# Optimization experiments

Hardware: AMD Instinct MI355X
Metric: run time of the kernel (lower is better)

The kernel has to match this reference:

```python
import math
import jax, jax.numpy as jnp
from jax import lax

D_MODEL = 1024
BATCH = 32
SEQ = 256
DEPTH = 2
DEC_BATCH = 8
DEC_SEQ = 1024
PAST_LEN = 256

GRID_W = 64
HEAD_DIM = 64
N_Q_HEADS = 8
N_KV_HEADS = 2
Q_PER_KV = N_Q_HEADS // N_KV_HEADS
ATTN_WIDTH = N_Q_HEADS * HEAD_DIM
KV_WIDTH = N_KV_HEADS * HEAD_DIM
FOURIER_WIDTH = D_MODEL // 4
FOURIER_GROUPS = 4
FOURIER_GROUP_DIM = FOURIER_WIDTH // FOURIER_GROUPS
HYENA_WIDTH = D_MODEL // 4
HYENA_ORDER = 2
HYENA_PROJ = (HYENA_ORDER + 1) * HYENA_WIDTH
SHORT_CONV = 3
HYENA_EMB_DIM = 33
HYENA_BANDS = (HYENA_EMB_DIM - 1) // 2
HYENA_FILTER_WIDTH = 64
HYENA_MIN_DECAY = 3.07
HYENA_MAX_DECAY = 15.35
MIX_WIDTH = FOURIER_WIDTH + HYENA_WIDTH + ATTN_WIDTH
IN_WIDTH = FOURIER_WIDTH + HYENA_PROJ + ATTN_WIDTH + 2 * KV_WIDTH
WINDOW = 128
BLOCK = 128
ROPE_BASE = 10000.0
D_FF = 2816
N_SUB = 3
RMS_EPS = 1e-6


F32 = jnp.float32


def rmsnorm(x, g):
    xf = x.astype(F32)
    y = xf * lax.rsqrt(jnp.mean(xf * xf, axis=-1, keepdims=True) + RMS_EPS)
    return (y * g.astype(F32)).astype(x.dtype)


def modulation(cvec, w, b):
    m = jax.nn.silu(cvec) @ w + b
    return m.reshape(m.shape[0], 1, N_SUB, 3, D_MODEL)


def swiglu(h, wg, wu, wd):
    return (jax.nn.silu(h @ wg) * (h @ wu)) @ wd


def fourier_mix(u):
    b, n, _ = u.shape
    uf = u.astype(F32).reshape(b, n, FOURIER_GROUPS, FOURIER_GROUP_DIM)
    y = jnp.fft.fft2(uf, axes=(1, 3), norm='ortho').real
    return y.reshape(b, n, FOURIER_WIDTH).astype(u.dtype)


def short_conv(x, w):
    n = x.shape[1]
    pad = SHORT_CONV // 2
    xp = jnp.pad(x, ((0, 0), (pad, pad), (0, 0)))
    return sum(xp[:, i:i + n] * w[i] for i in range(SHORT_CONV))


def hyena_filters(n, w1, b1, w2, b2, w3, freq, decay):
    d = jnp.arange(n, dtype=F32)
    t = jnp.linspace(0.0, 1.0, n, dtype=F32)[:, None]
    f = jnp.linspace(1e-4, HYENA_BANDS - 1, HYENA_BANDS, dtype=F32)
    ang = (2.0 * math.pi / n) * d[:, None] * f[None, :]
    feats = jnp.concatenate([t, jnp.cos(ang), -jnp.sin(ang)], axis=-1)
    fr = freq.astype(F32)
    h = jnp.sin(fr * (feats @ w1.astype(F32) + b1.astype(F32)))
    h = jnp.sin(fr * (h @ w2.astype(F32) + b2.astype(F32)))
    h = (h @ w3.astype(F32)).reshape(n, 2, HYENA_ORDER, HYENA_WIDTH)
    window = jnp.exp(-t[:, :, None] * jnp.abs(decay.astype(F32))[None])
    h = h * window[:, None]
    fwd, bwd = h[:, 0], h[:, 1]
    return jnp.concatenate([fwd, jnp.zeros_like(fwd[:1]), bwd[:0:-1]], axis=0)


def fft_long_conv(u, k, bias):
    n = u.shape[1]
    uf = jnp.fft.rfft(u.astype(F32), n=2 * n, axis=1)
    kf = jnp.fft.rfft(k, n=2 * n, axis=0)
    y = jnp.fft.irfft(uf * kf[None], n=2 * n, axis=1)[:, :n] / (2 * n)
    return (y + u.astype(F32) * bias.astype(F32)).astype(u.dtype)


def hyena_mix(u, conv_w, w1, b1, w2, b2, w3, freq, decay, bias):
    z = short_conv(u, conv_w)
    v, g1, g2 = jnp.split(z, HYENA_ORDER + 1, axis=-1)
    k = hyena_filters(u.shape[1], w1, b1, w2, b2, w3, freq, decay)
    z = g1 * fft_long_conv(v, k[:, 0], bias[0])
    return g2 * fft_long_conv(z, k[:, 1], bias[1])


def rope_half(x, ang):
    c = jnp.cos(ang)[None, :, None, :]
    s = jnp.sin(ang)[None, :, None, :]
    x1, x2 = jnp.split(x.astype(F32), 2, axis=-1)
    return jnp.concatenate([x1 * c - x2 * s, x2 * c + x1 * s], axis=-1)


def axial_rope(x):
    n = x.shape[1]
    rows = n // GRID_W
    row = jnp.repeat(jnp.arange(rows, dtype=F32), GRID_W)
    col = jnp.tile(jnp.arange(GRID_W, dtype=F32), rows)
    half = HEAD_DIM // 2
    inv = ROPE_BASE ** (-jnp.arange(0, half, 2, dtype=F32) / half)
    xr, xc = jnp.split(x, 2, axis=-1)
    out = jnp.concatenate([rope_half(xr, row[:, None] * inv[None]),
                           rope_half(xc, col[:, None] * inv[None])], axis=-1)
    return out.astype(x.dtype)


def latent_attention(q, k, v, ck, cv, sink):
    b, n = q.shape[:2]
    nb = n // BLOCK
    c_len = ck.shape[1]
    scale = HEAD_DIM ** -0.5
    qb = q.reshape(b, nb, BLOCK, N_KV_HEADS, Q_PER_KV, HEAD_DIM)
    pad = ((0, 0), (BLOCK, BLOCK), (0, 0), (0, 0))
    kb = jnp.pad(k, pad).reshape(b, nb + 2, BLOCK, N_KV_HEADS, HEAD_DIM)
    vb = jnp.pad(v, pad).reshape(b, nb + 2, BLOCK, N_KV_HEADS, HEAD_DIM)
    band = lambda t: jnp.concatenate([t[:, :-2], t[:, 1:-1], t[:, 2:]], axis=2)
    kband, vband = band(kb), band(vb)
    qi = jnp.arange(BLOCK)
    kj = jnp.arange(3 * BLOCK)
    blk = jnp.arange(nb)
    rel = kj[None, :] - BLOCK - qi[:, None]
    kpos = (blk[:, None] - 1) * BLOCK + kj[None, :]
    valid = (jnp.abs(rel) <= WINDOW)[None] & ((kpos >= 0) & (kpos < n))[:, None, :]
    s_loc = jnp.einsum('bnqhgd,bnshd->bnhgqs', qb, kband, preferred_element_type=F32) * scale
    s_loc = jnp.where(valid[None, :, None, None], s_loc, -jnp.inf)
    s_ctx = jnp.einsum('bnqhgd,bchd->bnhgqc', qb, ck, preferred_element_type=F32) * scale
    s_sink = jnp.broadcast_to(sink.astype(F32).reshape(N_KV_HEADS, Q_PER_KV)[None, None, :, :, None, None],
                              s_loc.shape[:-1] + (1,))
    p = jax.nn.softmax(jnp.concatenate([s_loc, s_ctx, s_sink], axis=-1), axis=-1)
    s_w = 3 * BLOCK
    o = (jnp.einsum('bnhgqs,bnshd->bnqhgd', p[..., :s_w].astype(v.dtype), vband)
         + jnp.einsum('bnhgqc,bchd->bnqhgd', p[..., s_w:s_w + c_len].astype(cv.dtype), cv))
    return o.reshape(b, n, ATTN_WIDTH)


def context_attention(q, k, v, sink):
    b, c_len = q.shape[:2]
    nq = c_len // BLOCK
    scale = HEAD_DIM ** -0.5
    qb = q.reshape(b, nq, BLOCK, N_KV_HEADS, Q_PER_KV, HEAD_DIM).transpose(1, 0, 2, 3, 4, 5)
    sink_col = sink.astype(F32).reshape(N_KV_HEADS, Q_PER_KV)

    def one_block(qblk):
        s = jnp.einsum('bqhgd,bchd->bhgqc', qblk, k, preferred_element_type=F32) * scale
        s_sink = jnp.broadcast_to(sink_col[None, :, :, None, None], s.shape[:-1] + (1,))
        p = jax.nn.softmax(jnp.concatenate([s, s_sink], axis=-1), axis=-1)[..., :c_len]
        return jnp.einsum('bhgqc,bchd->bqhgd', p.astype(v.dtype), v)

    o = lax.map(one_block, qb)
    return o.transpose(1, 0, 2, 3, 4, 5).reshape(b, c_len, ATTN_WIDTH)


def trunk_layer(x, m, latent, ctx_k, ctx_v, g, wg, wu, wd, w_in, w_out, conv_w,
                f_w1, f_b1, f_w2, f_b2, f_w3, f_freq, decay, hbias, sink):
    b, n, _ = x.shape
    h = rmsnorm(x, g[0]) * (1 + m[:, :, 0, 1]) + m[:, :, 0, 0]
    x = x + 0.5 * m[:, :, 0, 2] * rmsnorm(swiglu(h, wg[0], wu[0], wd[0]), g[1])
    h = rmsnorm(x, g[2]) * (1 + m[:, :, 1, 1]) + m[:, :, 1, 0]
    p = h @ w_in
    o1 = FOURIER_WIDTH
    o2 = o1 + HYENA_PROJ
    o3 = o2 + ATTN_WIDTH
    o4 = o3 + KV_WIDTH
    y_f = fourier_mix(p[..., :o1])
    y_h = hyena_mix(p[..., o1:o2], conv_w, f_w1, f_b1, f_w2, f_b2, f_w3, f_freq, decay, hbias)
    q = p[..., o2:o3].reshape(b, n, N_Q_HEADS, HEAD_DIM)
    k = p[..., o3:o4].reshape(b, n, N_KV_HEADS, HEAD_DIM)
    v = p[..., o4:].reshape(b, n, N_KV_HEADS, HEAD_DIM)
    if latent:
        y_a = latent_attention(axial_rope(q), axial_rope(k), v, ctx_k, ctx_v, sink)
    else:
        y_a = context_attention(q, k, v, sink)
    y = jnp.concatenate([y_f, y_h, y_a], axis=-1) @ w_out
    x = x + m[:, :, 1, 2] * rmsnorm(y, g[3])
    h = rmsnorm(x, g[4]) * (1 + m[:, :, 2, 1]) + m[:, :, 2, 0]
    x = x + 0.5 * m[:, :, 2, 2] * rmsnorm(swiglu(h, wg[1], wu[1], wd[1]), g[5])
    return x, k, v


def setup_inputs(seed: int = 0) -> dict:
    key = jax.random.key(seed)
    ks = jax.random.split(key, 24)
    nrm = lambda k, shape, s: jax.random.normal(k, shape, F32) * s
    kv_cache_shape = (DEC_BATCH, DEPTH, PAST_LEN, N_KV_HEADS, HEAD_DIM)
    return {
        'x_prompt': nrm(ks[0], (BATCH, SEQ, D_MODEL), 1.0),
        'x_sample': nrm(ks[1], (DEC_BATCH, DEC_SEQ, D_MODEL), 1.0),
        'cache_k': nrm(ks[2], kv_cache_shape, 1.0),
        'cache_v': nrm(ks[3], kv_cache_shape, 1.0),
        'c': nrm(ks[4], (DEC_BATCH, D_MODEL), 1.0),
        'c_ctx': nrm(ks[5], (D_MODEL,), 1.0),
        'w_mod': nrm(ks[6], (DEPTH, D_MODEL, 3 * N_SUB * D_MODEL), 0.5 * D_MODEL ** -0.5),
        'b_mod': nrm(ks[7], (DEPTH, 3 * N_SUB * D_MODEL), 0.02),
        'norm_g': 1.0 + nrm(ks[8], (DEPTH, 2 * N_SUB, D_MODEL), 0.05),
        'ffn_w_gate': nrm(ks[9], (DEPTH, 2, D_MODEL, D_FF), D_MODEL ** -0.5),
        'ffn_w_up': nrm(ks[10], (DEPTH, 2, D_MODEL, D_FF), D_MODEL ** -0.5),
        'ffn_w_down': nrm(ks[11], (DEPTH, 2, D_FF, D_MODEL), D_FF ** -0.5),
        'w_in': nrm(ks[12], (DEPTH, D_MODEL, IN_WIDTH), D_MODEL ** -0.5),
        'w_out': nrm(ks[13], (DEPTH, MIX_WIDTH, D_MODEL), MIX_WIDTH ** -0.5),
        'hyena_conv_w': nrm(ks[14], (DEPTH, SHORT_CONV, HYENA_PROJ), SHORT_CONV ** -0.5),
        'hyena_f_w1': nrm(ks[15], (DEPTH, HYENA_EMB_DIM, HYENA_FILTER_WIDTH), HYENA_EMB_DIM ** -0.5),
# ... rest of the reference not shown
```

## Files before the change

kernel.hip:

```cpp
#include <hip/hip_runtime.h>
#include <hip/hip_cooperative_groups.h>
#include <cstdio>
namespace cg = cooperative_groups;

#define LAS __attribute__((address_space(3)))
#ifndef DUP_PA
#define DUP_PA 1
#endif
#ifndef DUP_PB
#define DUP_PB 1
#endif
#ifndef DUP_PC
#define DUP_PC 1
#endif
#ifndef DUP_PD
#define DUP_PD 1
#endif
#ifndef DUP_HY
#define DUP_HY 1
#endif
#ifndef DUP_AT
#define DUP_AT 1
#endif
#ifndef DUP_GEMM
// ... 479 lines not shown
                    for (int e = 0; e < 4; ++e) part[(kg * 72 + cg * 4 + e) * 9 + i] = a[i][e];
            }
            __syncthreads();
            for (int i = tid; i < 72 * 9; i += NTHREADS) { const int c2 = i / 9, bc = i % 9; float s = 0.f;
#pragma unroll
                for (int g = 0; g < 28; ++g) s += part[(g * 72 + c2) * 9 + bc];
                ((float*)(ws + OFF_MOD))[((size_t)l * 9 + bc) * 9216 + j0 + c2] = s + p.in[7][l * 9216 + j0 + c2]; }
            __syncthreads();
        }
    }
    __syncthreads();
    {
        const int lane = tid & 63, wv = tid >> 6;
        float* h2s = lds;
        const int u0 = bid * 10; const int l = u0 / 1280;
        if (u0 < 2560) {
            const float* w1 = p.in[15] + l * 33 * 64; const float* b1 = p.in[16] + l * 64; const float* w2 = p.in[17] + l * 64 * 64; const float* b2 = p.in[18] + l * 64;
            const float* w3 = p.in[19] + (size_t)l * 64 * 1024; const float fr = p.in[20][l * 64 + lane];
            for (int q = wv; q < 10; q += 8) {
                const int rem = (u0 + q) % 1280; const int pass = rem >= 256; const int n = pass ? 1024 : 256; const int d = pass ? rem - 256 : rem;
                const float tt = (float)d / (float)(n - 1);
                float feat = 0.f;
                if (lane == 0) feat = tt;
                else if (lane < 33) { const int j = (lane - 1) & 15; const float fj = 1e-4f + (float)j * ((15.0f - 1e-4f) / 15.0f); const float ang = (PI2 / (float)n) * (float)d * fj;
                    feat = lane < 17 ? cosf(ang) : -sinf(ang); }
                float a1 = b1[lane];
#pragma unroll
                for (int i = 0; i < 33; ++i) a1 += __shfl(feat, i) * w1[i * 64 + lane];
                const float h1 = sinf(fr * a1);
                float a2 = b2[lane];
#pragma unroll
                for (int i = 0; i < 64; ++i) a2 += __shfl(h1, i) * w2[i * 64 + lane];
                h2s[lane * 12 + q] = sinf(fr * a2);
            }
            __syncthreads();
            float acc[2][10];
#pragma unroll
            for (int q = 0; q < 10; ++q) { acc[0][q] = 0.f; acc[1][q] = 0.f; }
#pragma unroll 8
            for (int i = 0; i < 64; ++i) {
                const float wa = w3[i * 1024 + tid], wb = w3[i * 1024 + 512 + tid];
                const f32x4 ha = *(const f32x4*)(h2s + i * 12), hb = *(const f32x4*)(h2s + i * 12 + 4); const float h8 = h2s[i * 12 + 8], h9 = h2s[i * 12 + 9];
                acc[0][0] += ha[0] * wa; acc[0][1] += ha[1] * wa; acc[0][2] += ha[2] * wa; acc[0][3] += ha[3] * wa; acc[0][4] += hb[0] * wa; acc[0][5] += hb[1] * wa; acc[0][6] += hb[2] * wa; acc[0][7] += hb[3] * wa; acc[0][8] += h8 * wa; acc[0][9] += h9 * wa;
                acc[1][0] += ha[0] * wb; acc[1][1] += ha[1] * wb; acc[1][2] += ha[2] * wb; acc[1][3] += ha[3] * wb; acc[1][4] += hb[0] * wb; acc[1][5] += hb[1] * wb; acc[1][6] += hb[2] * wb; acc[1][7] += hb[3] * wb; acc[1][8] += h8 * wb; acc[1][9] += h9 * wb;
            }
            const int ord = (tid >> 8) & 1, c = tid & 255;
            const float dec = fabsf(p.in[21][(l * 2 + ord) * 256 + c]);
            bf16_t* gl = (bf16_t*)(ws + OFF_FILT) + (size_t)l * G_L;
#pragma unroll
            for (int q = 0; q < 10; ++q) {
                const int rem = (u0 + q) % 1280; const int pass = rem >= 256; const int n = pass ? 1024 : 256; const int d = pass ? rem - 256 : rem;
                const float tt = (float)d / (float)(n - 1); const float win = expf(-tt * dec) / (float)(2 * n);
                bf16_t* g = gl + (pass ? G_CTX : 0) + ((size_t)ord * 256 + c) * (2 * n);
                g[n - 1 - d] = f2bf(acc[0][q] * win);
                g[d == 0 ? 2 * n - 1 : n - 1 + d] = d == 0 ? (bf16_t)0 : f2bf(acc[1][q] * win);
            }
        }
        __syncthreads();
    }
    __syncthreads();
    {
        bf16_t* FC = (bf16_t*)(ws + OFF_FC); bf16_t* FL = (bf16_t*)(ws + OFF_FL);
        const int gt = bid * NTHREADS + tid, gn = nb * NTHREADS;
        for (int i = gt; i < 256 * 512 + 1024 * 2048; i += gn) {
            int n, k, col; bf16_t* dst;
            if (i < 256 * 512) { n = 256; k = i >> 9; col = i & 511; dst = FC + i; } else { const int j = i - 256 * 512; n = 1024; k = j >> 11; col = j & 2047; dst = FL + j; }
            const int s = col >= n, t = col - s * n; const int ph = (k * t) & (n - 1);
            float sv, cv; sincosf(PI2 * (float)ph / (float)n, &sv, &cv);
            const float sc = rsqrtf(64.0f * (float)n);
            *dst = f2bf((s ? -sv : cv) * sc);
        }
        { bf16_t* CK = (bf16_t*)(ws + OFF_CKB); bf16_t* CV = (bf16_t*)(ws + OFF_CVT);
            for (int i = gt; i < 2 * 8 * 256 * 128; i += gn) {
                { const int c = i & 127, key = (i >> 7) & 255, b = (i >> 15) & 7, l = i >> 18;
                    CK[i] = f2bf(p.in[2][(((size_t)b * 2 + l) * 256 + key) * 128 + c]); }
                { const int key = i & 255, c = (i >> 8) & 127, b = (i >> 15) & 7, l = i >> 18;
                    CV[i] = f2bf(p.in[3][(((size_t)b * 2 + l) * 256 + key) * 128 + c]); }
            } }
        if (bid == 0) for (int i = tid; i < 64 * 16; i += NTHREADS) { const int pos = i >> 4, j = i & 15; const float inv = powf(10000.0f, -(float)(2 * j) / 32.0f);
            float sv, cv; sincosf((float)pos * inv, &sv, &cv); float* rp = (float*)(ws + OFF_ROPE); rp[2 * i] = cv; rp[2 * i + 1] = sv; }
    }
    __syncthreads();
}

template <int MODE>
__device__ void phase_row(const Params& p, int lpost, int spost, int lpre, int spre) {
    const int tid_ = opaque_tid(); const int lane = tid_ & 63, wv = tid_ >> 6;
    const float* mod = (const float*)(p.ws + OFF_MOD);
    const bf16_t* Y = (const bf16_t*)(p.ws + OFF_Y); const float* ssq = (const float*)(p.ws + OFF_SSQ);
    bf16_t* H = (bf16_t*)(p.ws + OFF_H);
    const float factor = (spost == 1) ? 1.0f : 0.5f;
    const int stride = gridDim.x * 8;
    for (int row0 = blockIdx.x * 8 + wv; row0 < NTOK; row0 += 2 * stride) {
        f32x4 x[2][4]; u32x2 yv[2][4]; f32x4 sq[2][4]; int bc[2]; bool ok[2];
#pragma unroll
        for (int q = 0; q < 2; ++q) {
            const int row = row0 + q * stride; ok[q] = row < NTOK; const int rw = ok[q] ? row : row0;
            bc[q] = rw < NCTX ? 0 : 1 + ((rw - NCTX) >> 10);
            if (MODE == 0) { const float* src = rw < NCTX ? p.in[0] + (size_t)rw * D : p.in[1] + (size_t)(rw - NCTX) * D;
#pragma unroll
                for (int j = 0; j < 4; ++j) x[q][j] = *(const f32x4*)(src + j * 256 + lane * 4); }
            else {
#pragma unroll
                for (int j = 0; j < 4; ++j) { x[q][j] = *(const f32x4*)(p.out + (size_t)rw * D + j * 256 + lane * 4); yv[q][j] = *(const u32x2*)(Y + (size_t)rw * D + j * 256 + lane * 4); }
                const f32x4* sp = (const f32x4*)(ssq + (size_t)rw * 16);
#pragma unroll
                for (int j = 0; j < 4; ++j) sq[q][j] = sp[j];
            }
        }
#pragma unroll
        for (int q = 0; q < 2; ++q) {
            const int row = row0 + q * stride;
            if (!ok[q]) continue;
            float* xr = p.out + (size_t)row * D;
            if (MODE != 0) {
                float tot = 0.f;
#pragma unroll
                for (int j = 0; j < 4; ++j) tot += (sq[q][j][0] + sq[q][j][1]) + (sq[q][j][2] + sq[q][j][3]);
                const float rstd = rsqrtf(tot * (1.0f / 1024.0f) + EPS) * factor;
                const float* gate = mod + ((size_t)lpost * 9 + bc[q]) * 9216 + spost * 3072 + 2048;
                const float* gp = p.in[8] + (lpost * 6 + 2 * spost + 1) * 1024;
#pragma unroll
                for (int j = 0; j < 4; ++j) { const int c = j * 256 + lane * 4;
                    const f32x4 gt = *(const f32x4*)(gate + c), gg = *(const f32x4*)(gp + c);
                    x[q][j][0] += gt[0] * gg[0] * rstd * __uint_as_float(yv[q][j].x << 16);
                    x[q][j][1] += gt[1] * gg[1] * rstd * __uint_as_float(yv[q][j].x & 0xFFFF0000u);
                    x[q][j][2] += gt[2] * gg[2] * rstd * __uint_as_float(yv[q][j].y << 16);
                    x[q][j][3] += gt[3] * gg[3] * rstd * __uint_as_float(yv[q][j].y & 0xFFFF0000u); }
            }
#pragma unroll
            for (int j = 0; j < 4; ++j) *(f32x4*)(xr + j * 256 + lane * 4) = x[q][j];
            if (MODE != 2) {
                float s = 0.f;
#pragma unroll
                for (int j = 0; j < 4; ++j) s += x[q][j][0] * x[q][j][0] + x[q][j][1] * x[q][j][1] + x[q][j][2] * x[q][j][2] + x[q][j][3] * x[q][j][3];
#pragma unroll
                for (int o = 32; o >= 1; o >>= 1) s += __shfl_xor(s, o);
                const float rs = rsqrtf(s * (1.0f / 1024.0f) + EPS);
                const float* mb = mod + ((size_t)lpre * 9 + bc[q]) * 9216 + spre * 3072;
                const float* gp = p.in[8] + (lpre * 6 + 2 * spre) * 1024;
#pragma unroll
                for (int j = 0; j < 4; ++j) { const int c = j * 256 + lane * 4;
                    const f32x4 sh = *(const f32x4*)(mb + c), scl = *(const f32x4*)(mb + 1024 + c), gg = *(const f32x4*)(gp + c);
                    f32x4 hh;
#pragma unroll
                    for (int e = 0; e < 4; ++e) hh[e] = x[q][j][e] * rs * gg[e] * (1.0f + scl[e]) + sh[e];
                    u32x2 w; w.x = pk_bf16(hh[0], hh[1]); w.y = pk_bf16(hh[2], hh[3]);
                    *(u32x2*)(H + (size_t)row * D + c) = w; }
            }
        }
    }
}

__device__ void attn_mfma(const Params& p, int l) {
    const int tid = opaque_tid(); const int lane = tid & 63, wv = tid >> 6, r = lane & 31, h = lane >> 5;
    const bf16_t* QB = (const bf16_t*)(p.ws + OFF_QB); const bf16_t* KB = (const bf16_t*)(p.ws + OFF_KB); const bf16_t* VT = (const bf16_t*)(p.ws + OFF_VB);
    const bf16_t* CK = (const bf16_t*)(p.ws + OFF_CKB); const bf16_t* CV = (const bf16_t*)(p.ws + OFF_CVT);
    bf16_t* YC = (bf16_t*)(p.ws + OFF_YCAT);
    const int g = wv & 3, qh = wv >> 2;
    for (int u = blockIdx.x; u < 512; u += gridDim.x) {
        const int pass = u < 256; const int v = u & 255;
        int b, kvh, qb, n, rowbase;
        if (!pass) { b = v >> 3; kvh = (v >> 2) & 1; qb = v & 3; n = 256; rowbase = b * 256; }
        else { b = v >> 5; kvh = (v >> 4) & 1; qb = v & 15; n = 1024; rowbase = NCTX + b * 1024; }
        const int head = kvh * 4 + g, q0w = qb * 64 + qh * 32;
        int klo = 0, khi = 256;
        if (pass) { klo = q0w - 128; if (klo < 0) klo = 0; khi = q0w + 160; if (khi > n) khi = n; }
        const int nA = (khi - klo) >> 5, nT = nA + (pass ? 8 : 0);
        const bf16_t* kA = KB + (size_t)(rowbase + klo) * 128 + kvh * 64;
        const bf16_t* vA = VT + (pass ? VT_LAT + (size_t)b * 128 * 1024 : (size_t)b * 128 * 256) + (size_t)kvh * 64 * n + klo;
        const bf16_t* kB = CK + ((size_t)(l * 8 + b) * 256) * 128 + kvh * 64;
        const bf16_t* vB = CV + ((size_t)(l * 8 + b) * 128 + kvh * 64) * 256;
        bf16x8 qf[4];
        { const bf16_t* qp = QB + (size_t)(rowbase + q0w + r) * 512 + head * 64 + 8 * h;
#pragma unroll
            for (int kk = 0; kk < 4; ++kk) qf[kk] = *(const bf16x8*)(qp + 16 * kk); }
        float m = p.in[23][l * 8 + head], lsum = 1.0f;
        f32x16 O0, O1;
#pragma unroll
        for (int i = 0; i < 16; ++i) { O0[i] = 0.f; O1[i] = 0.f; }
        bf16x8 kf[4];
        {
            const bf16_t* kp = (nA > 0 ? kA : kB) + (size_t)r * 128 + 8 * h;
#pragma unroll
            for (int kk = 0; kk < 4; ++kk) kf[kk] = *(const bf16x8*)(kp + 16 * kk);
        }
        for (int t = 0; t < nT; ++t) {
            const bool inA = t < nA;
            const bf16_t* vp = inA ? vA + (size_t)r * n + t * 32 + 4 * h : vB + (size_t)r * 256 + (t - nA) * 32 + 4 * h;
            const size_t vld = inA ? (size_t)n : (size_t)256;
            u32x2 vraw[2][2][2];
#pragma unroll
            for (int dt = 0; dt < 2; ++dt)
#pragma unroll
                for (int s = 0; s < 2; ++s)
#pragma unroll
                    for (int q = 0; q < 2; ++q) vraw[dt][s][q] = *(const u32x2*)(vp + (size_t)dt * 32 * vld + 16 * s + 8 * q);
            bf16x8 kn[4];
            { const int tn = (t + 1 < nT) ? t + 1 : t; const bool nInA = tn < nA;
                const bf16_t* kp = (nInA ? kA + (size_t)tn * 32 * 128 : kB + (size_t)(tn - nA) * 32 * 128) + (size_t)r * 128 + 8 * h;
#pragma unroll
                for (int kk = 0; kk < 4; ++kk) kn[kk] = *(const bf16x8*)(kp + 16 * kk); }
            f32x16 S;
#pragma unroll
            for (int i = 0; i < 16; ++i) S[i] = 0.f;
#pragma unroll
            for (int kk = 0; kk < 4; ++kk) S = __builtin_amdgcn_mfma_f32_32x32x16_bf16(kf[kk], qf[kk], S, 0, 0, 0);
            if (pass && inA) {
                const int dk = klo + t * 32 - q0w;
                if (dk <= -128 || dk >= 128) {
#pragma unroll
                    for (int i = 0; i < 16; ++i) { const int j = (i & 3) + 8 * (i >> 2) + 4 * h; int dd = dk + j - r; if (dd < 0) dd = -dd; if (dd > 128) S[i] = -1e30f; }
                }
            }
            float mx = S[0];
#pragma unroll
            for (int i = 1; i < 16; ++i) mx = fmaxf(mx, S[i]);
            mx = fmaxf(mx, __shfl_xor(mx, 32));
            const float mn = fmaxf(m, mx), corr = __expf(m - mn);
            m = mn;
            float rs = 0.f;
#pragma unroll
            for (int i = 0; i < 16; ++i) { S[i] = __expf(S[i] - mn); rs += S[i]; }
            rs += __shfl_xor(rs, 32);
            lsum = lsum * corr + rs;
#pragma unroll
            for (int i = 0; i < 16; ++i) { O0[i] *= corr; O1[i] *= corr; }
            bf16x8 pf[2];
#pragma unroll
            for (int s = 0; s < 2; ++s) { u32x4 w; w.x = pk_bf16(S[8 * s], S[8 * s + 1]); w.y = pk_bf16(S[8 * s + 2], S[8 * s + 3]); w.z = pk_bf16(S[8 * s + 4], S[8 * s + 5]); w.w = pk_bf16(S[8 * s + 6], S[8 * s + 7]);
                pf[s] = __builtin_bit_cast(bf16x8, w); }
#pragma unroll
            for (int s = 0; s < 2; ++s) {
                u32x4 a0; a0.x = vraw[0][s][0].x; a0.y = vraw[0][s][0].y; a0.z = vraw[0][s][1].x; a0.w = vraw[0][s][1].y;
                u32x4 a1; a1.x = vraw[1][s][0].x; a1.y = vraw[1][s][0].y; a1.z = vraw[1][s][1].x; a1.w = vraw[1][s][1].y;
                O0 = __builtin_amdgcn_mfma_f32_32x32x16_bf16(__builtin_bit_cast(bf16x8, a0), pf[s], O0, 0, 0, 0);
                O1 = __builtin_amdgcn_mfma_f32_32x32x16_bf16(__builtin_bit_cast(bf16x8, a1), pf[s], O1, 0, 0, 0);
            }
#pragma unroll
            for (int kk = 0; kk < 4; ++kk) kf[kk] = kn[kk];
        }
        const float inv = 1.0f / lsum;
        bf16_t* op = YC + (size_t)(rowbase + q0w + r) * 1024 + 512 + head * 64 + 4 * h;
#pragma unroll
        for (int gq = 0; gq < 4; ++gq) {
            u32x2 w0; w0.x = pk_bf16(O0[4 * gq] * inv, O0[4 * gq + 1] * inv); w0.y = pk_bf16(O0[4 * gq + 2] * inv, O0[4 * gq + 3] * inv);
            u32x2 w1; w1.x = pk_bf16(O1[4 * gq] * inv, O1[4 * gq + 1] * inv); w1.y = pk_bf16(O1[4 * gq + 2] * inv, O1[4 * gq + 3] * inv);
            *(u32x2*)(op + 8 * gq) = w0; *(u32x2*)(op + 32 + 8 * gq) = w1;
        }
    }
}


template <int NB  , int NBLK  >
__device__ __forceinline__ void hyena_unit(const Params& p, int l, int c, const bf16_t* __restrict__ HTp, int rowbase, const bf16_t* __restrict__ gb, LAS unsigned char* lds, int tid) {
    constexpr int n = 32 * NBLK, NI = 32 / NB, PAD = 32 * (NI - 1);
    constexpr int LENB = (2 * n * 2 - 64 + 255) / 256 * 256 + 64;
    constexpr int UROWB = ((n + 2 * PAD) * 2 + 255) / 256 * 256 + 16;
    constexpr int GSB = (2 * n + 8) * 2;
    constexpr int OFF_F0 = 0, OFF_F1 = 8 * LENB, OFF_U = 16 * LENB, OFF_U2 = OFF_U + NB * UROWB, OFF_G1 = OFF_U2 + NB * UROWB, OFF_G2 = OFF_G1 + NB * n * 2, OFF_GS = OFF_G2 + NB * n * 2;
    static_assert(OFF_GS + 2 * GSB <= 149 * 1024, "hyena LDS");
    const int lane = tid & 63, wv = tid >> 6, r = lane & 31, h = lane >> 5;
    const float* cw = p.in[14] + l * 3 * 768;
    if (tid < 2 * (2 * n / 8)) { const int o = tid / (2 * n / 8), k = tid % (2 * n / 8);
        *(LAS u32x4*)(lds + OFF_GS + o * GSB + k * 16) = *(const u32x4*)(gb + ((size_t)o * 256 + c) * (2 * n) + k * 8); }
    if (tid < 2) *(LAS u32x4*)(lds + OFF_GS + tid * GSB + 2 * n * 2) = (u32x4){0u, 0u, 0u, 0u};
    constexpr int NQ = 3 * NB * (n / 8) / NTHREADS;
#pragma unroll
    for (int it = 0; it < NQ; ++it) {
        const int q = tid + it * NTHREADS;
        const int w = q / (NB * (n / 8)), rem = q % (NB * (n / 8)), b = rem / (n / 8), t0 = (rem % (n / 8)) * 8;
        const int ch = w * 256 + c; const bf16_t* row = HTp + ((size_t)b * 768 + ch) * n;
        const float w0 = cw[ch], w1 = cw[768 + ch], w2 = cw[1536 + ch];
        const u32x4 raw = *(const u32x4*)(row + t0);
        float x[10];
        x[0] = t0 > 0 ? bf2f(row[t0 - 1]) : 0.f; x[9] = t0 + 8 < n ? bf2f(row[t0 + 8]) : 0.f;
        x[1] = __uint_as_float(raw.x << 16); x[2] = __uint_as_float(raw.x & 0xFFFF0000u); x[3] = __uint_as_float(raw.y << 16); x[4] = __uint_as_float(raw.y & 0xFFFF0000u);
        x[5] = __uint_as_float(raw.z << 16); x[6] = __uint_as_float(raw.z & 0xFFFF0000u); x[7] = __uint_as_float(raw.w << 16); x[8] = __uint_as_float(raw.w & 0xFFFF0000u);
        float z[8];
#pragma unroll
        for (int e = 0; e < 8; ++e) z[e] = x[e] * w0 + x[e + 1] * w1 + x[e + 2] * w2;
        u32x4 o; o.x = pk_bf16(z[0], z[1]); o.y = pk_bf16(z[2], z[3]); o.z = pk_bf16(z[4], z[5]); o.w = pk_bf16(z[6], z[7]);
        LAS unsigned char* dst = w == 0 ? lds + OFF_U + b * UROWB + (PAD + t0) * 2 : lds + (w == 1 ? OFF_G1 : OFF_G2) + (b * n + t0) * 2;
        *(LAS u32x4*)dst = o;
    }
    if (PAD > 0) {
        constexpr int FR = PAD / 8, BK_ = (UROWB / 2 - PAD - n) / 8;
        for (int q = tid; q < 2 * NB * (FR + BK_); q += NTHREADS) {
            const int buf = q / (NB * (FR + BK_)), rem = q % (NB * (FR + BK_)), b = rem / (FR + BK_), k = rem % (FR + BK_);
            const int e0 = k < FR ? k * 8 : PAD + n + (k - FR) * 8;
            *(LAS u32x4*)(lds + (buf ? OFF_U2 : OFF_U) + b * UROWB + e0 * 2) = (u32x4){0u, 0u, 0u, 0u};
        }
    }
    __syncthreads();
    if (tid < 2 * (2 * n / 8)) { const int o = tid / (2 * n / 8), k = tid % (2 * n / 8);
        const u32x4 lo = *(const LAS u32x4*)(lds + OFF_GS + o * GSB + k * 16), hi = *(const LAS u32x4*)(lds + OFF_GS + o * GSB + k * 16 + 16);
        const unsigned d[8] = {lo.x, lo.y, lo.z, lo.w, hi.x, hi.y, hi.z, hi.w};
        LAS unsigned char* fdst = lds + (o ? OFF_F1 : OFF_F0) + k * 16;
#pragma unroll
        for (int s = 0; s < 8; ++s) { u32x4 w;
            if ((s & 1) == 0) { w.x = d[s / 2]; w.y = d[s / 2 + 1]; w.z = d[s / 2 + 2]; w.w = d[s / 2 + 3]; }
            else { w.x = __builtin_amdgcn_alignbyte(d[s / 2 + 1], d[s / 2], 2); w.y = __builtin_amdgcn_alignbyte(d[s / 2 + 2], d[s / 2 + 1], 2);
                   w.z = __builtin_amdgcn_alignbyte(d[s / 2 + 3], d[s / 2 + 2], 2); w.w = __builtin_amdgcn_alignbyte(d[s / 2 + 4], d[s / 2 + 3], 2); }
            *(LAS u32x4*)(fdst + s * LENB) = w; }
    }
    __syncthreads();
    const int bcol = NB == 8 ? (r >> 2) : r, ioff = NB == 8 ? (r & 3) : 0, I0 = wv * NI, Icol = I0 + ioff;
    const int si = (7 - r) & 7;
    const int Dlo = I0 + NI - 1 - (NBLK - 1) - (NI - 1), Dhi = I0 + NI - 1;
    bf16_t* YC = (bf16_t*)(p.ws + OFF_YCAT);
#pragma unroll
    for (int o = 0; o < 2; ++o) {
        const LAS unsigned char* ap = lds + (o ? OFF_F1 : OFF_F0) + si * LENB + (n - 1 - r + 8 * h - si) * 2 - 64 * Dlo;
        const LAS unsigned char* bp = lds + (o ? OFF_U2 : OFF_U) + bcol * UROWB + (PAD + 32 * Icol + 8 * h) * 2 - 64 * Dlo;
        f32x16 acc;
#pragma unroll
        for (int i = 0; i < 16; ++i) acc[i] = 0.f;
#pragma unroll 4
        for (int D = Dlo; D <= Dhi; ++D) {
            const bf16x8 a0 = *(const LAS bf16x8*)ap, a1 = *(const LAS bf16x8*)(ap + 32);
            const bf16x8 b0 = *(const LAS bf16x8*)bp, b1 = *(const LAS bf16x8*)(bp + 32);
            acc = __builtin_amdgcn_mfma_f32_32x32x16_bf16(a0, b0, acc, 0, 0, 0);
            acc = __builtin_amdgcn_mfma_f32_32x32x16_bf16(a1, b1, acc, 0, 0, 0);
            ap -= 64; bp -= 64;
        }
        const float bias = p.in[22][(l * 2 + o) * 256 + c];
#pragma unroll
        for (int g = 0; g < 4; ++g) {
            const int t0 = 32 * Icol + 8 * g + 4 * h;
            const u32x2 uin = *(const LAS u32x2*)(lds + (o ? OFF_U2 : OFF_U) + bcol * UROWB + (PAD + t0) * 2);
            const u32x2 gin = *(const LAS u32x2*)(lds + (o ? OFF_G2 : OFF_G1) + (bcol * n + t0) * 2);
            float y[4];
            y[0] = __uint_as_float(gin.x << 16) * (acc[4 * g] + bias * __uint_as_float(uin.x << 16));
            y[1] = __uint_as_float(gin.x & 0xFFFF0000u) * (acc[4 * g + 1] + bias * __uint_as_float(uin.x & 0xFFFF0000u));
            y[2] = __uint_as_float(gin.y << 16) * (acc[4 * g + 2] + bias * __uint_as_float(uin.y << 16));
            y[3] = __uint_as_float(gin.y & 0xFFFF0000u) * (acc[4 * g + 3] + bias * __uint_as_float(uin.y & 0xFFFF0000u));
            if (o == 0) { u32x2 w; w.x = pk_bf16(y[0], y[1]); w.y = pk_bf16(y[2], y[3]);
                *(LAS u32x2*)(lds + OFF_U2 + bcol * UROWB + (PAD + t0) * 2) = w; }
            else { bf16_t* dst = YC + (size_t)(rowbase + bcol * n + t0) * 1024 + 256 + c;
#pragma unroll
                for (int e = 0; e < 4; ++e) dst[(size_t)e * 1024] = f2bf(y[e]); }
        }
        __syncthreads();
    }
}
__device__ void hyena_mfma(const Params& p, int l, LAS unsigned char* lds) {
    const int tid = opaque_tid();
    const bf16_t* HT = (const bf16_t*)(p.ws + OFF_HT);
    const bf16_t* gl = (const bf16_t*)(p.ws + OFF_FILT) + (size_t)l * G_L;
    for (int u = blockIdx.x; u < 512; u += gridDim.x) {
        if (u < 256) hyena_unit<8, 32>(p, l, u, HT + HT_LAT, NCTX, gl + G_CTX, lds, tid);
        else hyena_unit<32, 8>(p, l, u - 256, HT, 0, gl, lds, tid);
    }
}

__global__ void __launch_bounds__(NTHREADS, 2) fwd_megakernel(Params p) {
    extern __shared__ __attribute__((aligned(16))) unsigned char shm[];
    cg::grid_group grid = cg::this_grid();
    LAS unsigned char* lds = (LAS unsigned char*)shm;
    float* ldsf = (float*)shm;
    unsigned char* ws = p.ws;
    const int G = gridDim.x, c = blockIdx.x;

    volatile LAS unsigned* xst = (volatile LAS unsigned*)(lds + 149 * 1024);
    if (threadIdx.x < 4) xst[threadIdx.x] = 0u;
    __syncthreads();
    const XcdBarrier xb = xcd_barrier_post((unsigned*)(ws + OFF_BAR), xst);
    for (int _d = 0; _d < DUP_PREP; ++_d) { phase_prep(p, ldsf); __syncthreads(); }
    if (p.ws == nullptr) grid.sync();
    GSYNC();
    phase_row<0>(p, 0, 0, 0, 0);
    GSYNC();
    for (int l = 0; l < 2; ++l) {
        for (int s = 0; s < 3; ++s) {
            if (s != 1) {
                const int fs = s >> 1;
                { pg8::Gemm g{(const bf16_t*)(ws + OFF_H), (const bf16_t*)(ws + OFF_WGU + (l * 2 + fs) * SZ_WGU), NTOK, 5632, 1024, 1024, 1024};
                    pg8::StaticOrder S; S.init(g.M, g.N, G, c); EpiSwiglu E{(bf16_t*)(ws + OFF_ACT)};
                    for (int _d = 0; _d < DUP_GEMM; ++_d) pg8::gemm_phase(lds, g, S, E); }
                GSYNC();
                { pg8::Gemm g{(const bf16_t*)(ws + OFF_ACT), (const bf16_t*)(ws + OFF_WD + (l * 2 + fs) * SZ_WD), NTOK, 1024, DFF, DFF, DFF};
                    pg8::StaticOrder S; S.init(g.M, g.N, G, c); EpiYssq E{(bf16_t*)(ws + OFF_Y), (float*)(ws + OFF_SSQ)};
                    for (int _d = 0; _d < DUP_GEMM; ++_d) pg8::gemm_phase(lds, g, S, E); }
                GSYNC();
            } else {
                { pg8::Gemm g{(const bf16_t*)(ws + OFF_H), (const bf16_t*)(ws + OFF_WIN + l * SZ_WIN), NTOK, 2048, 1024, 1024, 1024};
                    pg8::StaticOrder S; S.init(g.M, g.N, G, c);
                    EpiWin E{(bf16_t*)(ws + OFF_ZT), (bf16_t*)(ws + OFF_HT), (bf16_t*)(ws + OFF_QB), (bf16_t*)(ws + OFF_KB), (bf16_t*)(ws + OFF_VB), (const float*)(ws + OFF_ROPE),
                             p.out + (size_t)NTOK * D, p.out + (size_t)NTOK * D + (size_t)32 * 2 * 256 * 128, l};
                    for (int _d = 0; _d < DUP_GEMM; ++_d) pg8::gemm_phase(lds, g, S, E); }
                GSYNC();
                { pg8::Gemm g{(const bf16_t*)(ws + OFF_FL), (const bf16_t*)(ws + OFF_ZT) + ZT_LAT, 1024, 2048, 2048, 2048, 2048};
                    pg8::StaticOrder S; S.init(g.M, g.N, G, c); EpiFourier E{(bf16_t*)(ws + OFF_YCAT), NCTX, 1024};
                    for (int _d = 0; _d < DUP_GEMM; ++_d) pg8::gemm_phase(lds, g, S, E); }
                { pg8::Gemm g{(const bf16_t*)(ws + OFF_FC), (const bf16_t*)(ws + OFF_ZT), 256, 8192, 512, 512, 512};
                    pg8::StaticOrder S; S.init(g.M, g.N, G, c - 32); EpiFourier E{(bf16_t*)(ws + OFF_YCAT), 0, 256};
                    for (int _d = 0; _d < DUP_GEMM; ++_d) pg8::gemm_phase(lds, g, S, E); }
                __syncthreads();
                for (int _d = 0; _d < DUP_HY; ++_d) hyena_mfma(p, l, lds);
                for (int _d = 0; _d < DUP_AT; ++_d) attn_mfma(p, l);
                GSYNC();
                { pg8::Gemm g{(const bf16_t*)(ws + OFF_YCAT), (const bf16_t*)(ws + OFF_WOUT + l * SZ_WOUT), NTOK, 1024, 1024, 1024, 1024};
                    pg8::StaticOrder S; S.init(g.M, g.N, G, c); EpiYssq E{(bf16_t*)(ws + OFF_Y), (float*)(ws + OFF_SSQ)};
                    for (int _d = 0; _d < DUP_GEMM; ++_d) pg8::gemm_phase(lds, g, S, E); }
                GSYNC();
            }
            if (l == 1 && s == 2) phase_row<2>(p, l, s, 0, 0);
            else { const int ln = s == 2 ? l + 1 : l, sn = s == 2 ? 0 : s + 1; phase_row<1>(p, l, s, ln, sn); }
            if (!(l == 1 && s == 2)) GSYNC();
        }
    }
}

extern "C" void kernel_launch(void* const* d_in, const int* in_sizes, int n_in, void* d_out, int out_size, void* d_ws, size_t ws_size, hipStream_t stream) {
    constexpr int LDS_BYTES = 149 * 1024 + 256;
    static int grid_blocks = 0;
    if (!grid_blocks) {
        if (n_in != 24 || ws_size < WS_END) { fprintf(stderr, "kernel_launch: bad inputs (n_in %d) or workspace too small (%zu < %zu)\n", n_in, ws_size, (size_t)WS_END); grid_blocks = -1; return; }
        int dev = 0, cus = 0, per_cu = 0;
        hipGetDevice(&dev);
        hipDeviceGetAttribute(&cus, hipDeviceAttributeMultiprocessorCount, dev);
        if (hipFuncSetAttribute((const void*)fwd_megakernel, hipFuncAttributeMaxDynamicSharedMemorySize, LDS_BYTES) != hipSuccess) fprintf(stderr, "kernel_launch: hipFuncSetAttribute failed\n");
        hipOccupancyMaxActiveBlocksPerMultiprocessor(&per_cu, (const void*)fwd_megakernel, NTHREADS, LDS_BYTES);
        if (per_cu < 1) { fprintf(stderr, "kernel_launch: occupancy query says %d blocks per CU\n", per_cu); per_cu = 1; }
        (void)hipGetLastError();
        grid_blocks = cus * per_cu;
        if (grid_blocks > 256) grid_blocks = 256;
    }
    if (grid_blocks < 0) return;
    Params p{};
    for (int i = 0; i < 24; ++i) p.in[i] = (const float*)d_in[i];
    p.out = (float*)d_out; p.ws = (unsigned char*)d_ws;
    (void)hipMemsetAsync((unsigned char*)d_ws + OFF_BAR, 0, 16384, stream);
    void* args[] = {&p};
    hipError_t e = hipLaunchCooperativeKernel((const void*)fwd_megakernel, dim3(grid_blocks), dim3(NTHREADS), args, LDS_BYTES, stream);
    if (e != hipSuccess) fprintf(stderr, "cooperative launch failed: %s (grid %d)\n", hipGetErrorString(e), grid_blocks);
}
```

Before: 2.022 ms.

## Stage shared K/V tiles in LDS for block-cooperative windowed attention

Attention units now cooperatively load the union K/V window for both query halves of a 64-row block into padded LDS rows, then each wave reads K/V fragments from LDS instead of issuing per-wave global loads. Cached context K/V for the latent pass are prefetched into registers during the windowed pass and swapped into LDS afterwards. This removes redundant global reads across the four query-head waves sharing a KV head. In exchange it adds block-wide barriers per unit and LDS pressure, and it drops the old register double-buffering of K.

```diff
diff --git a/kernel.hip b/kernel.hip
--- a/kernel.hip
+++ b/kernel.hip
@@ -655,105 +655,137 @@
     }
 }
 
-__device__ void attn_mfma(const Params& p, int l) {
-    const int tid = opaque_tid(); const int lane = tid & 63, wv = tid >> 6, r = lane & 31, h = lane >> 5;
+constexpr int AT_KROWB = 144;
+constexpr int AT_VROWB_A = 784, AT_VROWB_B = 528;
+constexpr int AT_OFF_V = 320 * AT_KROWB;
+struct AttnState { f32x16 O0, O1; float m, lsum; };
+template <bool MASK>
+__device__ __forceinline__ void attn_tiles(AttnState& st, const bf16x8 (&qf)[4], const LAS unsigned char* Kl, const LAS unsigned char* Vl, int vrowb, int t0, int t1, int dk0, int r, int h) {
+    for (int t = t0; t < t1; ++t) {
+        const LAS unsigned char* kp = Kl + (t * 32 + r) * AT_KROWB + h * 16;
+        bf16x8 kf[4];
+#pragma unroll
+        for (int kk = 0; kk < 4; ++kk) kf[kk] = *(const LAS bf16x8*)(kp + kk * 32);
+        const LAS unsigned char* vp = Vl + r * vrowb + (t * 32 + 4 * h) * 2;
+        u32x2 vraw[2][2][2];
+#pragma unroll
+        for (int dt = 0; dt < 2; ++dt)
+#pragma unroll
+            for (int s = 0; s < 2; ++s)
+#pragma unroll
+                for (int q = 0; q < 2; ++q) vraw[dt][s][q] = *(const LAS u32x2*)(vp + dt * 32 * vrowb + (16 * s + 8 * q) * 2);
+        f32x16 S;
+#pragma unroll
+        for (int i = 0; i < 16; ++i) S[i] = 0.f;
+#pragma unroll
+        for (int kk = 0; kk < 4; ++kk) S = __builtin_amdgcn_mfma_f32_32x32x16_bf16(kf[kk], qf[kk], S, 0, 0, 0);
+        if (MASK) {
+            const int dk = dk0 + t * 32;
+            if (dk <= -128 || dk >= 128) {
+#pragma unroll
+                for (int i = 0; i < 16; ++i) { const int j = (i & 3) + 8 * (i >> 2) + 4 * h; int dd = dk + j - r; if (dd < 0) dd = -dd; if (dd > 128) S[i] = -1e30f; }
+            }
+        }
+        float mx = S[0];
+#pragma unroll
+        for (int i = 1; i < 16; ++i) mx = fmaxf(mx, S[i]);
+        mx = fmaxf(mx, __shfl_xor(mx, 32));
+        const float mn = fmaxf(st.m, mx), corr = __expf(st.m - mn);
+        st.m = mn;
+        float rs = 0.f;
+#pragma unroll
+        for (int i = 0; i < 16; ++i) { S[i] = __expf(S[i] - mn); rs += S[i]; }
+        rs += __shfl_xor(rs, 32);
+        st.lsum = st.lsum * corr + rs;
+#pragma unroll
+        for (int i = 0; i < 16; ++i) { st.O0[i] *= corr; st.O1[i] *= corr; }
+        bf16x8 pf[2];
+#pragma unroll
+        for (int s = 0; s < 2; ++s) { u32x4 w; w.x = pk_bf16(S[8 * s], S[8 * s + 1]); w.y = pk_bf16(S[8 * s + 2], S[8 * s + 3]); w.z = pk_bf16(S[8 * s + 4], S[8 * s + 5]); w.w = pk_bf16(S[8 * s + 6], S[8 * s + 7]);
+            pf[s] = __builtin_bit_cast(bf16x8, w); }
+#pragma unroll
+        for (int s = 0; s < 2; ++s) {
+            u32x4 a0; a0.x = vraw[0][s][0].x; a0.y = vraw[0][s][0].y; a0.z = vraw[0][s][1].x; a0.w = vraw[0][s][1].y;
+            u32x4 a1; a1.x = vraw[1][s][0].x; a1.y = vraw[1][s][0].y; a1.z = vraw[1][s][1].x; a1.w = vraw[1][s][1].y;
+            st.O0 = __builtin_amdgcn_mfma_f32_32x32x16_bf16(__builtin_bit_cast(bf16x8, a0), pf[s], st.O0, 0, 0, 0);
+            st.O1 = __builtin_amdgcn_mfma_f32_32x32x16_bf16(__builtin_bit_cast(bf16x8, a1), pf[s], st.O1, 0, 0, 0);
+        }
+    }
+}
+__device__ __forceinline__ void attn_unit(const Params& p, int l, int u, LAS unsigned char* lds, int tid) {
+    const int lane = tid & 63, wv = tid >> 6, r = lane & 31, h = lane >> 5;
     const bf16_t* QB = (const bf16_t*)(p.ws + OFF_QB); const bf16_t* KB = (const bf16_t*)(p.ws + OFF_KB); const bf16_t* VT = (const bf16_t*)(p.ws + OFF_VB);
     const bf16_t* CK = (const bf16_t*)(p.ws + OFF_CKB); const bf16_t* CV = (const bf16_t*)(p.ws + OFF_CVT);
     bf16_t* YC = (bf16_t*)(p.ws + OFF_YCAT);
     const int g = wv & 3, qh = wv >> 2;
-    for (int u = blockIdx.x; u < 512; u += gridDim.x) {
-        const int pass = u < 256; const int v = u & 255;
-        int b, kvh, qb, n, rowbase;
-        if (!pass) { b = v >> 3; kvh = (v >> 2) & 1; qb = v & 3; n = 256; rowbase = b * 256; }
-        else { b = v >> 5; kvh = (v >> 4) & 1; qb = v & 15; n = 1024; rowbase = NCTX + b * 1024; }
-        const int head = kvh * 4 + g, q0w = qb * 64 + qh * 32;
+    const int pass = u < 256; const int v = u & 255;
+    int b, kvh, qb, n, rowbase;
+    if (!pass) { b = v >> 3; kvh = (v >> 2) & 1; qb = v & 3; n = 256; rowbase = b * 256; }
+    else { b = v >> 5; kvh = (v >> 4) & 1; qb = v & 15; n = 1024; rowbase = NCTX + b * 1024; }
+    const int head = kvh * 4 + g, q0w = qb * 64 + qh * 32;
+    int kloU = 0, khiU = 256;
+    if (pass) { kloU = qb * 64 - 128; if (kloU < 0) kloU = 0; khiU = qb * 64 + 192; if (khiU > n) khiU = n; }
+    const int nkA = khiU - kloU, npc = nkA * 8, vpr = nkA >> 3;
+    const bf16_t* kA = KB + (size_t)(rowbase + kloU) * 128 + kvh * 64;
+    const bf16_t* vA = VT + (pass ? VT_LAT + (size_t)b * 128 * 1024 : (size_t)b * 128 * 256) + (size_t)kvh * 64 * n + kloU;
+    {
+        u32x4 kr[5], vr[5];
+#pragma unroll
+        for (int it = 0; it < 5; ++it) { const int idx = tid + it * NTHREADS;
+            if (idx < npc) { kr[it] = *(const u32x4*)(kA + (size_t)(idx >> 3) * 128 + (idx & 7) * 8);
+                const int d = idx / vpr, j = idx - d * vpr; vr[it] = *(const u32x4*)(vA + (size_t)d * n + j * 8); } }
+#pragma unroll
+        for (int it = 0; it < 5; ++it) { const int idx = tid + it * NTHREADS;
+            if (idx < npc) { *(LAS u32x4*)(lds + (idx >> 3) * AT_KROWB + (idx & 7) * 16) = kr[it];
+                const int d = idx / vpr, j = idx - d * vpr; *(LAS u32x4*)(lds + AT_OFF_V + d * AT_VROWB_A + j * 16) = vr[it]; } }
+    }
+    bf16x8 qf[4];
+    { const bf16_t* qp = QB + (size_t)(rowbase + q0w + r) * 512 + head * 64 + 8 * h;
+#pragma unroll
+        for (int kk = 0; kk < 4; ++kk) qf[kk] = *(const bf16x8*)(qp + 16 * kk); }
+    AttnState st; st.m = p.in[23][l * 8 + head]; st.lsum = 1.0f;
+#pragma unroll
+    for (int i = 0; i < 16; ++i) { st.O0[i] = 0.f; st.O1[i] = 0.f; }
+    __syncthreads();
+    u32x4 kb[4], vb[4];
+    if (pass) {
+        const bf16_t* kB = CK + ((size_t)(l * 8 + b) * 256) * 128 + kvh * 64;
+        const bf16_t* vB = CV + ((size_t)(l * 8 + b) * 128 + kvh * 64) * 256;
+#pragma unroll
+        for (int it = 0; it < 4; ++it) { const int idx = tid + it * NTHREADS;
+            kb[it] = *(const u32x4*)(kB + (size_t)(idx >> 3) * 128 + (idx & 7) * 8);
+            vb[it] = *(const u32x4*)(vB + (size_t)(idx >> 5) * 256 + (idx & 31) * 8); }
+    }
+    {
         int klo = 0, khi = 256;
         if (pass) { klo = q0w - 128; if (klo < 0) klo = 0; khi = q0w + 160; if (khi > n) khi = n; }
-        const int nA = (khi - klo) >> 5, nT = nA + (pass ? 8 : 0);
-        const bf16_t* kA = KB + (size_t)(rowbase + klo) * 128 + kvh * 64;
-        const bf16_t* vA = VT + (pass ? VT_LAT + (size_t)b * 128 * 1024 : (size_t)b * 128 * 256) + (size_t)kvh * 64 * n + klo;
-        const bf16_t* kB = CK + ((size_t)(l * 8 + b) * 256) * 128 + kvh * 64;
-        const bf16_t* vB = CV + ((size_t)(l * 8 + b) * 128 + kvh * 64) * 256;
-        bf16x8 qf[4];
-        { const bf16_t* qp = QB + (size_t)(rowbase + q0w + r) * 512 + head * 64 + 8 * h;
-#pragma unroll
-            for (int kk = 0; kk < 4; ++kk) qf[kk] = *(const bf16x8*)(qp + 16 * kk); }
-        float m = p.in[23][l * 8 + head], lsum = 1.0f;
-        f32x16 O0, O1;
-#pragma unroll
-        for (int i = 0; i < 16; ++i) { O0[i] = 0.f; O1[i] = 0.f; }
-        bf16x8 kf[4];
-        {
-            const bf16_t* kp = (nA > 0 ? kA : kB) + (size_t)r * 128 + 8 * h;
-#pragma unroll
-            for (int kk = 0; kk < 4; ++kk) kf[kk] = *(const bf16x8*)(kp + 16 * kk);
-        }
-        for (int t = 0; t < nT; ++t) {
-            const bool inA = t < nA;
-            const bf16_t* vp = inA ? vA + (size_t)r * n + t * 32 + 4 * h : vB + (size_t)r * 256 + (t - nA) * 32 + 4 * h;
-            const size_t vld = inA ? (size_t)n : (size_t)256;
-            u32x2 vraw[2][2][2];
-#pragma unroll
-            for (int dt = 0; dt < 2; ++dt)
-#pragma unroll
-                for (int s = 0; s < 2; ++s)
-#pragma unroll
-                    for (int q = 0; q < 2; ++q) vraw[dt][s][q] = *(const u32x2*)(vp + (size_t)dt * 32 * vld + 16 * s + 8 * q);
-            bf16x8 kn[4];
-            { const int tn = (t + 1 < nT) ? t + 1 : t; const bool nInA = tn < nA;
-                const bf16_t* kp = (nInA ? kA + (size_t)tn * 32 * 128 : kB + (size_t)(tn - nA) * 32 * 128) + (size_t)r * 128 + 8 * h;
-#pragma unroll
-                for (int kk = 0; kk < 4; ++kk) kn[kk] = *(const bf16x8*)(kp + 16 * kk); }
-            f32x16 S;
-#pragma unroll
-            for (int i = 0; i < 16; ++i) S[i] = 0.f;
-#pragma unroll
-            for (int kk = 0; kk < 4; ++kk) S = __builtin_amdgcn_mfma_f32_32x32x16_bf16(kf[kk], qf[kk], S, 0, 0, 0);
-            if (pass && inA) {
-                const int dk = klo + t * 32 - q0w;
-                if (dk <= -128 || dk >= 128) {
-#pragma unroll
-                    for (int i = 0; i < 16; ++i) { const int j = (i & 3) + 8 * (i >> 2) + 4 * h; int dd = dk + j - r; if (dd < 0) dd = -dd; if (dd > 128) S[i] = -1e30f; }
-                }
-            }
-            float mx = S[0];
-#pragma unroll
-            for (int i = 1; i < 16; ++i) mx = fmaxf(mx, S[i]);
-            mx = fmaxf(mx, __shfl_xor(mx, 32));
-            const float mn = fmaxf(m, mx), corr = __expf(m - mn);
-            m = mn;
-            float rs = 0.f;
-#pragma unroll
-            for (int i = 0; i < 16; ++i) { S[i] = __expf(S[i] - mn); rs += S[i]; }
-            rs += __shfl_xor(rs, 32);
-            lsum = lsum * corr + rs;
-#pragma unroll
-            for (int i = 0; i < 16; ++i) { O0[i] *= corr; O1[i] *= corr; }
-            bf16x8 pf[2];
-#pragma unroll
-            for (int s = 0; s < 2; ++s) { u32x4 w; w.x = pk_bf16(S[8 * s], S[8 * s + 1]); w.y = pk_bf16(S[8 * s + 2], S[8 * s + 3]); w.z = pk_bf16(S[8 * s + 4], S[8 * s + 5]); w.w = pk_bf16(S[8 * s + 6], S[8 * s + 7]);
-                pf[s] = __builtin_bit_cast(bf16x8, w); }
-#pragma unroll
-            for (int s = 0; s < 2; ++s) {
-                u32x4 a0; a0.x = vraw[0][s][0].x; a0.y = vraw[0][s][0].y; a0.z = vraw[0][s][1].x; a0.w = vraw[0][s][1].y;
-                u32x4 a1; a1.x = vraw[1][s][0].x; a1.y = vraw[1][s][0].y; a1.z = vraw[1][s][1].x; a1.w = vraw[1][s][1].y;
-                O0 = __builtin_amdgcn_mfma_f32_32x32x16_bf16(__builtin_bit_cast(bf16x8, a0), pf[s], O0, 0, 0, 0);
-                O1 = __builtin_amdgcn_mfma_f32_32x32x16_bf16(__builtin_bit_cast(bf16x8, a1), pf[s], O1, 0, 0, 0);
-            }
-#pragma unroll
-            for (int kk = 0; kk < 4; ++kk) kf[kk] = kn[kk];
-        }
-        const float inv = 1.0f / lsum;
-        bf16_t* op = YC + (size_t)(rowbase + q0w + r) * 1024 + 512 + head * 64 + 4 * h;
-#pragma unroll
-        for (int gq = 0; gq < 4; ++gq) {
-            u32x2 w0; w0.x = pk_bf16(O0[4 * gq] * inv, O0[4 * gq + 1] * inv); w0.y = pk_bf16(O0[4 * gq + 2] * inv, O0[4 * gq + 3] * inv);
-            u32x2 w1; w1.x = pk_bf16(O1[4 * gq] * inv, O1[4 * gq + 1] * inv); w1.y = pk_bf16(O1[4 * gq + 2] * inv, O1[4 * gq + 3] * inv);
-            *(u32x2*)(op + 8 * gq) = w0; *(u32x2*)(op + 32 + 8 * gq) = w1;
-        }
-    }
-}
-
+        const int t0 = (klo - kloU) >> 5, t1 = (khi - kloU) >> 5;
+        if (pass) attn_tiles<true>(st, qf, lds, lds + AT_OFF_V, AT_VROWB_A, t0, t1, kloU - q0w, r, h);
+        else attn_tiles<false>(st, qf, lds, lds + AT_OFF_V, AT_VROWB_A, t0, t1, 0, r, h);
+    }
+    if (pass) {
+        __syncthreads();
+#pragma unroll
+        for (int it = 0; it < 4; ++it) { const int idx = tid + it * NTHREADS;
+            *(LAS u32x4*)(lds + (idx >> 3) * AT_KROWB + (idx & 7) * 16) = kb[it];
+            *(LAS u32x4*)(lds + AT_OFF_V + (idx >> 5) * AT_VROWB_B + (idx & 31) * 16) = vb[it]; }
+        __syncthreads();
+        attn_tiles<false>(st, qf, lds, lds + AT_OFF_V, AT_VROWB_B, 0, 8, 0, r, h);
+    }
+    const float inv = 1.0f / st.lsum;
+    bf16_t* op = YC + (size_t)(rowbase + q0w + r) * 1024 + 512 + head * 64 + 4 * h;
+#pragma unroll
+    for (int gq = 0; gq < 4; ++gq) {
+        u32x2 w0; w0.x = pk_bf16(st.O0[4 * gq] * inv, st.O0[4 * gq + 1] * inv); w0.y = pk_bf16(st.O0[4 * gq + 2] * inv, st.O0[4 * gq + 3] * inv);
+        u32x2 w1; w1.x = pk_bf16(st.O1[4 * gq] * inv, st.O1[4 * gq + 1] * inv); w1.y = pk_bf16(st.O1[4 * gq + 2] * inv, st.O1[4 * gq + 3] * inv);
+        *(u32x2*)(op + 8 * gq) = w0; *(u32x2*)(op + 32 + 8 * gq) = w1;
+    }
+    __syncthreads();
+}
+__device__ void attn_mfma(const Params& p, int l, LAS unsigned char* lds) {
+    const int tid = opaque_tid();
+    for (int u = blockIdx.x; u < 512; u += gridDim.x) attn_unit(p, l, u, lds, tid);
+}
 
 template <int NB  , int NBLK  >
 __device__ __forceinline__ void hyena_unit(const Params& p, int l, int c, const bf16_t* __restrict__ HTp, int rowbase, const bf16_t* __restrict__ gb, LAS unsigned char* lds, int tid) {
@@ -901,7 +933,7 @@
                     for (int _d = 0; _d < DUP_GEMM; ++_d) pg8::gemm_phase(lds, g, S, E); }
                 __syncthreads();
                 for (int _d = 0; _d < DUP_HY; ++_d) hyena_mfma(p, l, lds);
-                for (int _d = 0; _d < DUP_AT; ++_d) attn_mfma(p, l);
+                for (int _d = 0; _d < DUP_AT; ++_d) attn_mfma(p, l, lds);
                 GSYNC();
                 { pg8::Gemm g{(const bf16_t*)(ws + OFF_YCAT), (const bf16_t*)(ws + OFF_WOUT + l * SZ_WOUT), NTOK, 1024, 1024, 1024, 1024};
                     pg8::StaticOrder S; S.init(g.M, g.N, G, c); EpiYssq E{(bf16_t*)(ws + OFF_Y), (float*)(ws + OFF_SSQ)};
```

New measurement: 1.904 ms. 1.06x faster.
